# Kernel optimization log

Measured on AMD Instinct MI355X. Metric: run time of the kernel, lower is better.

Reference implementation:

```python
"""Two layers of a bidirectional hybrid encoder trunk.

Each layer (macaron + sandwich normalisation):
  x = x + 1/2 * post1(SwiGLU_1(pre1(x)))
  x = x +        post2(Mixer(pre2(x)))
  x = x + 1/2 * post3(SwiGLU_2(pre3(x)))
Mixer = Griffin-style parallel branches on the same normalised input:
  one combined input projection -> [B | C | h | q | k | v | gate logits]
  branch A: short gated conv  y_A = W_convout( B * conv3( C * h ) )  (centred depthwise width-3)
  branch B: differential attention (two softmax maps per head, weighted difference with learned lambda,
            per-head RMSNorm, (1 - lambda_init) scale), partial rotary (theta 5e5) on the first quarter
            of each q/k head dimension, bidirectional, swept over 128-query blocks; y_B = W_attnout(o)
  merge: m = sigmoid(g_A) * y_A + sigmoid(g_B) * y_B (per-channel gates from the input), out = W_o m.
Inputs: x (BATCH, SEQ, D_MODEL) float32 plus per-layer stacked parameters.
Output: (BATCH, SEQ, D_MODEL).
"""
import math
import jax, jax.numpy as jnp
from jax import lax

D_MODEL = 1024
BATCH = 8
SEQ = 2048
DEPTH = 2

CONV_WIDTH = D_MODEL
CONV_K = 3
HEAD_DIM = 64
V_HEAD_DIM = 2 * HEAD_DIM
N_DIFF_HEADS = D_MODEL // V_HEAD_DIM
QK_WIDTH = N_DIFF_HEADS * 2 * HEAD_DIM
ATTN_WIDTH = N_DIFF_HEADS * V_HEAD_DIM
ROT_DIM = HEAD_DIM // 4
ROPE_THETA = 500000.0
Q_BLOCK = 128
D_FF = ((8 * D_MODEL // 3 + 255) // 256) * 256
NORM_EPS = 1e-6
N_BRANCHES = 2
IN_WIDTH = 3 * CONV_WIDTH + 2 * QK_WIDTH + ATTN_WIDTH + N_BRANCHES * D_MODEL


def rmsnorm(x, w):
    xf = x.astype(jnp.float32)
    y = xf * lax.rsqrt(jnp.mean(xf * xf, axis=-1, keepdims=True) + NORM_EPS)
    return (y * w.astype(jnp.float32)).astype(x.dtype)


def swiglu(x, w13, w2):
    g, u = jnp.split(x @ w13, 2, axis=-1)
    return (jax.nn.silu(g) * u) @ w2


def rope_tables(seq_len):
    pos = jnp.arange(seq_len, dtype=jnp.float32)
    inv = ROPE_THETA ** (-jnp.arange(0, ROT_DIM, 2, dtype=jnp.float32) / ROT_DIM)
    ang = pos[:, None] * inv[None, :]
    return jnp.cos(ang), jnp.sin(ang)


def apply_partial_rope(t, cos, sin):
    c = cos[None, :, None, None, :].astype(t.dtype)
    s = sin[None, :, None, None, :].astype(t.dtype)
    half = ROT_DIM // 2
    t1 = t[..., :half]
    t2 = t[..., half:ROT_DIM]
    return jnp.concatenate([t1 * c - t2 * s, t2 * c + t1 * s, t[..., ROT_DIM:]], axis=-1)


def short_conv(u, w):
    up = jnp.pad(u, ((0, 0), (1, 1), (0, 0)))
    s = u.shape[1]
    return up[:, 0:s] * w[0] + up[:, 1:s + 1] * w[1] + up[:, 2:s + 2] * w[2]


def diff_attention(q, k, v, lam, lam_init, subln_w):
    b, s = q.shape[0], q.shape[1]
    nb = s // Q_BLOCK
    qb = q.reshape(b, nb, Q_BLOCK, N_DIFF_HEADS, 2, HEAD_DIM).transpose(1, 0, 3, 4, 2, 5)
    kt = k.transpose(0, 2, 3, 1, 4)
    vt = v.transpose(0, 2, 1, 3)
    scale = HEAD_DIM ** -0.5

    def block(qblk):
        sc = jnp.einsum('bhcqd,bhckd->bhcqk', qblk, kt).astype(jnp.float32) * scale
        p = jax.nn.softmax(sc, axis=-1)
        a = p[:, :, 0] - lam * p[:, :, 1]
        return jnp.einsum('bhqk,bhkd->bhqd', a.astype(vt.dtype), vt)

    o = lax.map(block, qb)
    o = o.transpose(1, 0, 3, 2, 4).reshape(b, s, N_DIFF_HEADS, V_HEAD_DIM)
    o = rmsnorm(o, subln_w) * (1.0 - lam_init)
    return o.reshape(b, s, ATTN_WIDTH)


def token_mixer(h, w_in, b_gate, conv_w, w_conv_out, w_attn_out, lam_vec, subln_w, w_o,
                lam_init, cos, sin):
    b, s = h.shape[0], h.shape[1]
    z = h @ w_in
    c0 = CONV_WIDTH
    q0 = 3 * c0
    idx = [c0, 2 * c0, q0, q0 + QK_WIDTH, q0 + 2 * QK_WIDTH, q0 + 2 * QK_WIDTH + ATTN_WIDTH]
    bg, cg, hc, q, k, v, gl = jnp.split(z, idx, axis=-1)
    y_conv = (bg * short_conv(cg * hc, conv_w)) @ w_conv_out
    q = apply_partial_rope(q.reshape(b, s, N_DIFF_HEADS, 2, HEAD_DIM), cos, sin)
    k = apply_partial_rope(k.reshape(b, s, N_DIFF_HEADS, 2, HEAD_DIM), cos, sin)
    v = v.reshape(b, s, N_DIFF_HEADS, V_HEAD_DIM)
    lv = lam_vec.astype(jnp.float32)
    lam = jnp.exp(jnp.sum(lv[0] * lv[1])) - jnp.exp(jnp.sum(lv[2] * lv[3])) + lam_init
    y_attn = diff_attention(q, k, v, lam, lam_init, subln_w) @ w_attn_out
    g_conv, g_attn = jnp.split(jax.nn.sigmoid(gl + b_gate), 2, axis=-1)
    return (g_conv * y_conv + g_attn * y_attn) @ w_o


def setup_inputs(seed: int = 0) -> dict:
    key = jax.random.key(seed)
    ks = jax.random.split(key, 14)
    nrm = jax.random.normal
    D = D_MODEL
    return {
        "x": nrm(ks[0], (BATCH, SEQ, D), jnp.float32),
        "w_in": nrm(ks[1], (DEPTH, D, IN_WIDTH), jnp.float32) * D ** -0.5,
        "b_gate": nrm(ks[2], (DEPTH, N_BRANCHES * D), jnp.float32) * 0.01,
        "conv_w": nrm(ks[3], (DEPTH, CONV_K, CONV_WIDTH), jnp.float32) * CONV_K ** -0.5,
        "w_conv_out": nrm(ks[4], (DEPTH, CONV_WIDTH, D), jnp.float32) * CONV_WIDTH ** -0.5,
        "w_attn_out": nrm(ks[5], (DEPTH, ATTN_WIDTH, D), jnp.float32) * ATTN_WIDTH ** -0.5,
        "lam_vec": nrm(ks[6], (DEPTH, 4, HEAD_DIM), jnp.float32) * 0.1,
        "subln_w": 1.0 + 0.02 * nrm(ks[7], (DEPTH, V_HEAD_DIM), jnp.float32),
        "w_o": nrm(ks[8], (DEPTH, D, D), jnp.float32) * D ** -0.5,
        "ffn1_w13": nrm(ks[9], (DEPTH, D, 2 * D_FF), jnp.float32) * D ** -0.5,
        "ffn1_w2": nrm(ks[10], (DEPTH, D_FF, D), jnp.float32) * D_FF ** -0.5,
        "ffn2_w13": nrm(ks[11], (DEPTH, D, 2 * D_FF), jnp.float32) * D ** -0.5,
        "ffn2_w2": nrm(ks[12], (DEPTH, D_FF, D), jnp.float32) * D_FF ** -0.5,
        "norm_w": 1.0 + 0.02 * nrm(ks[13], (DEPTH, 6, D), jnp.float32),
    }


def reference(x, w_in, b_gate, conv_w, w_conv_out, w_attn_out, lam_vec, subln_w, w_o,
              ffn1_w13, ffn1_w2, ffn2_w13, ffn2_w2, norm_w):
    cos, sin = rope_tables(x.shape[1])
    for l in range(DEPTH):
        nw = norm_w[l]
        lam_init = 0.8 - 0.6 * math.exp(-0.3 * l)
        x = x + 0.5 * rmsnorm(swiglu(rmsnorm(x, nw[0]), ffn1_w13[l], ffn1_w2[l]), nw[1])
        m = token_mixer(rmsnorm(x, nw[2]), w_in[l], b_gate[l], conv_w[l], w_conv_out[l],
                        w_attn_out[l], lam_vec[l], subln_w[l], w_o[l], lam_init, cos, sin)
        x = x + rmsnorm(m, nw[3])
        x = x + 0.5 * rmsnorm(swiglu(rmsnorm(x, nw[4]), ffn2_w13[l], ffn2_w2[l]), nw[5])
    return x
```

## Files before the change

### kernel.hip

```cpp
#include <hip/hip_runtime.h>
#include <hip/hip_cooperative_groups.h>
#include <cstdio>
namespace cg = cooperative_groups;
__device__ __forceinline__ int opaque_tid() { int t = threadIdx.x; asm volatile("" : "+v"(t)); return t; }
namespace pg8 {
#define PG8_LAS __attribute__((address_space(3)))
typedef unsigned short bf16_t;
typedef short bf16x8 __attribute__((ext_vector_type(8)));
typedef float f32x4 __attribute__((ext_vector_type(4)));
typedef unsigned u32x4 __attribute__((ext_vector_type(4)));
constexpr int BM = 256, BK = 64, HALF = 128, HTB = HALF * BK * 2  , STAGE_BYTES = 8 * HTB, NXCD = 8, WGM = 8;

__host__ __device__ __forceinline__ int lds_byte(int r, int c) { const int st = (r >> 4) * 2 + (c >> 5), rr = r & 15, cc = c & 31, ob = rr * 64 + cc * 2; return st * 1024 + (ob ^ (((ob >> 9) & 1) << 5)); }
__host__ __device__ __forceinline__ void stage_rc(int b, int& R, int& C) { const int st = b / 1024, sb = b % 1024, swz = sb ^ (((sb >> 9) & 1) << 5); R = (st >> 1) * 16 + swz / 64; C = (st & 1) * 32 + (swz % 64) / 2; }
__host__ __device__ __forceinline__ int perm32(int rho) { const int n = rho >> 4, i = rho & 15; return 8 * (i >> 2) + 4 * n + (i & 3); }

struct Unit { int pm, pn; };
struct Gemm { const bf16_t* A; const bf16_t* Bt; int M, N, K; };

struct StaticOrder {
    int nM, nN, nwg, G, c;
    __host__ __device__ void init(int M, int N, int G_, int c_) { nM = M / BM; nN = N / BM; nwg = nM * nN; G = G_; c = c_; }
    __host__ __device__ bool next(int i, Unit& u) const {
        const long L = (long)i * G + c; if (L >= nwg) return false;
        int wgid = (int)L; { const int q = nwg / NXCD, r = nwg % NXCD, xcd = wgid % NXCD, off = wgid / NXCD; wgid = (xcd < r ? xcd * (q + 1) : r * (q + 1) + (xcd - r) * q) + off; }
        const int nig = WGM * nN, gid = wgid / nig, fm = gid * WGM, gsz = (nM - fm) < WGM ? (nM - fm) : WGM;
        u.pm = fm + ((wgid % nig) % gsz); u.pn = (wgid % nig) / gsz; return true;
    }
    __device__ __forceinline__ void a_ready(const Unit&) const {}
    __device__ __forceinline__ void done(const Unit&) const {}
};
template <class Epi, class Sched, bool ALIGN_EPI = false, bool SP2 = false>
__device__ __forceinline__ void gemm_phase(PG8_LAS unsigned char* lds, const Gemm g, const Sched& S, const Epi& E) {
    const int tid = opaque_tid(), wid = __builtin_amdgcn_readfirstlane(tid >> 6), lane = tid & 63, wr = wid >> 2, wc = wid & 3, fr = lane & 15, fq = lane >> 4;
    const int K = g.K, nt = K / BK;
    unsigned voffA[2], voffB[2];
#pragma unroll
    for (int i = 0; i < 2; ++i) { int R, C; stage_rc(tid * 16 + i * 8192, R, C); const int Rb = Epi::PERM ? ((R & ~31) + perm32(R & 31)) : R;
        voffA[i] = (unsigned)(R * K + C) * 2u; voffB[i] = (unsigned)(Rb * K + C) * 2u; }
    const size_t kstep = (size_t)(BK * 2);
    const size_t hstep = (size_t)HALF * K * 2;
    const size_t tstep = 2 * hstep;
    const unsigned ldsw = (unsigned)wid * 1024u;
    const int aoff = lds_byte(wr * 64 + fr, fq * 8), boff = lds_byte(wc * 32 + fr, fq * 8);
#define PG8_SA(b, h) (((b) * 2 + (h)) * HTB)
#define PG8_SB(b, h) ((4 + (b) * 2 + (h)) * HTB)
#define PG8_STAGE(bufoff, gbase, voff) do { _Pragma("unroll") for (int _i = 0; _i < 2; ++_i) \
        __builtin_amdgcn_global_load_lds((const unsigned*)((const char*)(gbase) + (voff)[_i]), (PG8_LAS unsigned*)(lds + (bufoff) + ldsw + _i * 8192), 16, 0, 0); } while (0)
#define PG8_LDA(dst, b, h) do { _Pragma("unroll") for (int m = 0; m < 4; ++m) _Pragma("unroll") for (int k = 0; k < 2; ++k) dst[m][k] = *(const PG8_LAS bf16x8*)(lds + PG8_SA(b, h) + aoff + m * 2048 + k * 1024); } while (0)
#define PG8_LDB(dst, b, h) do { _Pragma("unroll") for (int n = 0; n < 2; ++n) _Pragma("unroll") for (int k = 0; k < 2; ++k) dst[n][k] = *(const PG8_LAS bf16x8*)(lds + PG8_SB(b, h) + boff + n * 2048 + k * 1024); } while (0)
#define PG8_MMA(ai, bj, At, Bt) do { __builtin_amdgcn_s_setprio(1); _Pragma("unroll") for (int m = 0; m < 4; ++m) _Pragma("unroll") for (int n = 0; n < 2; ++n) _Pragma("unroll") for (int k = 0; k < 2; ++k) \
        acc[ai][bj][m][n] = __builtin_amdgcn_mfma_f32_16x16x32_bf16(Bt[n][k], At[m][k], acc[ai][bj][m][n], 0, 0, 0); __builtin_amdgcn_s_setprio(0); } while (0)
#define PG8_WAIT_V(n) asm volatile("s_waitcnt vmcnt(" #n ")" ::: "memory")
#define PG8_WAIT_L(n) asm volatile("s_waitcnt lgkmcnt(" #n ")" ::: "memory")
#define PG8_BAR __builtin_amdgcn_s_barrier()
#define PG8_SCHED __builtin_amdgcn_sched_barrier(0)
    Unit cur, nxt; int ui = 0;
    if (!S.next(0, cur)) return;
    f32x4 acc[2][2][4][2];
#pragma unroll
    for (int a = 0; a < 2; ++a)
#pragma unroll
        for (int b = 0; b < 2; ++b)
#pragma unroll
            for (int m = 0; m < 4; ++m)
#pragma unroll
                for (int n = 0; n < 2; ++n) acc[a][b][m][n] = (f32x4){0.f, 0.f, 0.f, 0.f};
    bf16x8 At[4][2], B0[2][2], B1[2][2];
    const char* cA = (const char*)g.A + (size_t)cur.pm * tstep; const char* cB = (const char*)g.Bt + (size_t)cur.pn * tstep;
    S.a_ready(cur);
    if constexpr (SP2) {
        PG8_STAGE(PG8_SB(0, 0), cB, voffB); PG8_STAGE(PG8_SB(0, 1), cB + hstep, voffB); PG8_STAGE(PG8_SA(0, 0), cA, voffA); PG8_STAGE(PG8_SA(0, 1), cA + hstep, voffA);
        if (wr == 1) PG8_BAR;
        PG8_WAIT_V(2); PG8_BAR;
        PG8_STAGE(PG8_SB(1, 0), cB + kstep, voffB); PG8_STAGE(PG8_SA(1, 0), cA + kstep, voffA); PG8_STAGE(PG8_SB(1, 1), cB + hstep + kstep, voffB);
        PG8_WAIT_V(6); PG8_BAR;
    } else {
        PG8_STAGE(PG8_SB(0, 0), cB, voffB); PG8_STAGE(PG8_SA(0, 0), cA, voffA); PG8_STAGE(PG8_SB(0, 1), cB + hstep, voffB); PG8_STAGE(PG8_SA(0, 1), cA + hstep, voffA);
        if (wr == 1) PG8_BAR;
        PG8_WAIT_V(4); PG8_BAR;
        PG8_STAGE(PG8_SB(1, 0), cB + kstep, voffB); PG8_STAGE(PG8_SA(1, 0), cA + kstep, voffA); PG8_STAGE(PG8_SB(1, 1), cB + hstep + kstep, voffB);
        PG8_WAIT_V(6); PG8_BAR;
    }
    for (;;) {
        const bool has_next = S.next(ui + 1, nxt);
        const char* nA = has_next ? (const char*)g.A + (size_t)nxt.pm * tstep : cA; const char* nB = has_next ? (const char*)g.Bt + (size_t)nxt.pn * tstep : cB;
        for (int t = 0; t < nt; t += 2) {
            const bool last = (t == nt - 2);
            const char* a1 = cA + (size_t)(t + 1) * kstep;
            const char* a2 = last ? nA : cA + (size_t)(t + 2) * kstep; const char* b2 = last ? nB : cB + (size_t)(t + 2) * kstep;
            const char* a3 = a2 + kstep; const char* b3 = b2 + kstep;
            if (last && has_next) S.a_ready(nxt);
            if constexpr (SP2) {
            PG8_LDB(B0, 0, 0); PG8_LDB(B1, 0, 1); PG8_SCHED; PG8_LDA(At, 0, 0); PG8_STAGE(PG8_SA(1, 1), a1 + hstep, voffA);
            PG8_WAIT_V(8); PG8_WAIT_L(0); PG8_BAR; PG8_MMA(0, 0, At, B0); PG8_MMA(0, 1, At, B1); PG8_BAR; PG8_SCHED;
            PG8_LDA(At, 0, 1); PG8_STAGE(PG8_SB(0, 0), b2, voffB); PG8_STAGE(PG8_SB(0, 1), b2 + hstep, voffB); PG8_STAGE(PG8_SA(0, 0), a2, voffA);
            PG8_WAIT_V(8); PG8_WAIT_L(0); PG8_BAR; PG8_MMA(1, 0, At, B0); PG8_MMA(1, 1, At, B1); PG8_BAR; PG8_SCHED;
            PG8_LDB(B0, 1, 0); PG8_LDB(B1, 1, 1); PG8_SCHED; PG8_LDA(At, 1, 0); PG8_STAGE(PG8_SA(0, 1), a2 + hstep, voffA);
            PG8_WAIT_V(8); PG8_WAIT_L(0); PG8_BAR; PG8_MMA(0, 0, At, B0); PG8_MMA(0, 1, At, B1); PG8_BAR; PG8_SCHED;
            PG8_LDA(At, 1, 1); PG8_STAGE(PG8_SB(1, 0), b3, voffB); PG8_STAGE(PG8_SB(1, 1), b3 + hstep, voffB); PG8_STAGE(PG8_SA(1, 0), a3, voffA);
            PG8_WAIT_V(8); PG8_WAIT_L(0); PG8_BAR; PG8_MMA(1, 0, At, B0); PG8_MMA(1, 1, At, B1); PG8_BAR; PG8_SCHED;
            } else {
            PG8_LDB(B0, 0, 0); PG8_SCHED; PG8_LDA(At, 0, 0); PG8_STAGE(PG8_SA(1, 1), a1 + hstep, voffA);
            PG8_WAIT_L(8); PG8_BAR; PG8_WAIT_L(0); PG8_MMA(0, 0, At, B0); PG8_BAR; PG8_SCHED;
            PG8_LDB(B1, 0, 1); PG8_STAGE(PG8_SB(0, 0), b2, voffB);
            PG8_BAR; PG8_WAIT_L(0); PG8_MMA(0, 1, At, B1); PG8_BAR;
            PG8_LDA(At, 0, 1); PG8_STAGE(PG8_SA(0, 0), a2, voffA);
            PG8_BAR; PG8_WAIT_L(0); PG8_MMA(1, 0, At, B0); PG8_BAR; PG8_SCHED;
            PG8_STAGE(PG8_SB(0, 1), b2 + hstep, voffB);
            PG8_WAIT_V(6); PG8_BAR; PG8_MMA(1, 1, At, B1); PG8_BAR;
            PG8_LDB(B0, 1, 0); PG8_SCHED; PG8_LDA(At, 1, 0); PG8_STAGE(PG8_SA(0, 1), a2 + hstep, voffA);
            PG8_WAIT_L(8); PG8_BAR; PG8_WAIT_L(0); PG8_MMA(0, 0, At, B0); PG8_BAR; PG8_SCHED;
            PG8_LDB(B1, 1, 1); PG8_STAGE(PG8_SB(1, 0), b3, voffB);
            PG8_BAR; PG8_WAIT_L(0); PG8_MMA(0, 1, At, B1); PG8_BAR;
            PG8_LDA(At, 1, 1); PG8_STAGE(PG8_SA(1, 0), a3, voffA);
            PG8_BAR; PG8_WAIT_L(0); PG8_MMA(1, 0, At, B0); PG8_BAR; PG8_SCHED;
            PG8_STAGE(PG8_SB(1, 1), b3 + hstep, voffB);
            PG8_WAIT_V(6); PG8_BAR; PG8_MMA(1, 1, At, B1); PG8_BAR;
            }
        }
        if constexpr (ALIGN_EPI) { if (wr == 0) PG8_BAR; }
        if constexpr (!Epi::AFTER_DRAIN) { E(acc, cur, wr, wc, fr, fq); S.done(cur); }
        if (!has_next) break;
#pragma unroll
        for (int a = 0; a < 2; ++a)
#pragma unroll
            for (int b = 0; b < 2; ++b)
#pragma unroll
                for (int m = 0; m < 4; ++m)
#pragma unroll
                    for (int n = 0; n < 2; ++n) acc[a][b][m][n] = (f32x4){0.f, 0.f, 0.f, 0.f};
        cur = nxt; cA = nA; cB = nB; ++ui;
        if constexpr (ALIGN_EPI) { if (wr == 1) PG8_BAR; }
    }
    PG8_WAIT_V(0);
    if constexpr (!ALIGN_EPI) { if (wr == 0) PG8_BAR; }
    PG8_BAR;
    if constexpr (Epi::AFTER_DRAIN) { E.fused(acc, cur, wr, wc, fr, fq, lds, wid, lane); S.done(cur); }
#undef PG8_SA
#undef PG8_SB
#undef PG8_STAGE
#undef PG8_LDA
#undef PG8_LDB
#undef PG8_MMA
#undef PG8_WAIT_V
#undef PG8_WAIT_L
#undef PG8_BAR
#undef PG8_SCHED
}
typedef float f32x2 __attribute__((ext_vector_type(2)));
typedef unsigned u32x2v __attribute__((ext_vector_type(2)));
typedef __bf16 bf2_t __attribute__((ext_vector_type(2)));
__device__ __forceinline__ unsigned pk_bf16(float a, float b) { f32x2 v = {a, b}; bf2_t r = __builtin_convertvector(v, bf2_t); return __builtin_bit_cast(unsigned, r); }
__device__ __forceinline__ float bf_lo(unsigned w) { return __uint_as_float(w << 16); }
__device__ __forceinline__ float bf_hi(unsigned w) { return __uint_as_float(w & 0xffff0000u); }
__device__ __forceinline__ float sigmoidf_(float x) { return __builtin_amdgcn_rcpf(1.0f + __builtin_amdgcn_exp2f(-1.44269504f * x)); }

struct EpiF32 {
    static constexpr bool PERM = false, AFTER_DRAIN = false;
    float* C; int ldc;
    __device__ __forceinline__ void operator()(const f32x4 (&acc)[2][2][4][2], const Unit& u, int wr, int wc, int fr, int fq) const {
        const int row0 = u.pm * BM + wr * 64 + fr, col0 = u.pn * BM + wc * 32 + 4 * fq;
#pragma unroll
        for (int ai = 0; ai < 2; ++ai)
#pragma unroll
            for (int m = 0; m < 4; ++m) { float* rowp = C + (size_t)(row0 + ai * HALF + m * 16) * ldc + col0;
#pragma unroll
                for (int bj = 0; bj < 2; ++bj)
#pragma unroll
// ... 48 lines not shown
    const bf16_t* gl; int ldg; const float* bg; bf16_t* m1; bf16_t* mb; int ldc;
    __device__ __forceinline__ void operator()(const f32x4 (&acc)[2][2][4][2], const Unit& u, int wr, int wc, int fr, int fq) const {
        const int row0 = u.pm * BM + wr * 64 + fr, col0 = u.pn * BM + wc * 32 + 8 * fq;
#pragma unroll
        for (int bj = 0; bj < 2; ++bj) { const int col = col0 + bj * HALF;
            const f32x4 b0 = *(const f32x4*)(bg + col), b1 = *(const f32x4*)(bg + col + 4);
#pragma unroll
            for (int ai = 0; ai < 2; ++ai)
#pragma unroll
                for (int m = 0; m < 4; ++m) { const size_t row = (size_t)(row0 + ai * HALF + m * 16);
                    const u32x4 gw = *(const u32x4*)(gl + row * ldg + col);
                    f32x4 g0 = {bf_lo(gw.x), bf_hi(gw.x), bf_lo(gw.y), bf_hi(gw.y)}, g1 = {bf_lo(gw.z), bf_hi(gw.z), bf_lo(gw.w), bf_hi(gw.w)};
                    g0 += b0; g1 += b1; f32x4 v0 = acc[ai][bj][m][0], v1 = acc[ai][bj][m][1];
#pragma unroll
                    for (int j = 0; j < 4; ++j) { v0[j] *= sigmoidf_(g0[j]); v1[j] *= sigmoidf_(g1[j]); }
                    bf16_t* mp = m1 + row * ldc + col;
                    if (PASS == 2) { const u32x4 pw = *(const u32x4*)mp;
                        v0 += (f32x4){bf_lo(pw.x), bf_hi(pw.x), bf_lo(pw.y), bf_hi(pw.y)}; v1 += (f32x4){bf_lo(pw.z), bf_hi(pw.z), bf_lo(pw.w), bf_hi(pw.w)}; }
                    u32x4 w; w.x = pk_bf16(v0[0], v0[1]); w.y = pk_bf16(v0[2], v0[3]); w.z = pk_bf16(v1[0], v1[1]); w.w = pk_bf16(v1[2], v1[3]);
                    *(u32x4*)((PASS == 1 ? mp : mb + row * ldc + col)) = w; } }
    }
};
struct EpiNormRes {
    static constexpr bool PERM = false, AFTER_DRAIN = true;
    const float* xin; float* x; const float* wpost; float scale; const float* wpre; bf16_t* h; float* slots; unsigned* cnt; unsigned ex0;
    __device__ __forceinline__ void stats(const f32x4 (&v)[2][2][4][2], const Unit& u, int wr, int wc, int fr, int fq, PG8_LAS unsigned char* lds, int wid, int lane, unsigned ex) const {
        PG8_LAS float* P = (PG8_LAS float*)lds;
        PG8_LAS float* S = (PG8_LAS float*)(lds + 4096);
#pragma unroll
        for (int ai = 0; ai < 2; ++ai)
#pragma unroll
            for (int m = 0; m < 4; ++m) { float s = 0.f;
#pragma unroll
                for (int bj = 0; bj < 2; ++bj)
#pragma unroll
                    for (int n = 0; n < 2; ++n) { const f32x4 t = v[ai][bj][m][n]; s += (t[0] * t[0] + t[1] * t[1]) + (t[2] * t[2] + t[3] * t[3]); }
                s += __shfl_xor(s, 16); s += __shfl_xor(s, 32);
                if (fq == 0) P[(ai * HALF + wr * 64 + m * 16 + fr) * 4 + wc] = s; }
        asm volatile("s_waitcnt lgkmcnt(0)" ::: "memory"); __builtin_amdgcn_s_barrier(); asm volatile("" ::: "memory");
        const int row = wid * 32 + (lane & 31);
        float* slot = slots + ((size_t)(ex & 1u) * 16384 + (size_t)(u.pm * BM + row)) * 4;
        if (lane < 32) { const float tot = (P[row * 4 + 0] + P[row * 4 + 1]) + (P[row * 4 + 2] + P[row * 4 + 3]);
            __hip_atomic_store(slot + u.pn, tot, __ATOMIC_RELAXED, __HIP_MEMORY_SCOPE_AGENT); }
        asm volatile("s_waitcnt vmcnt(0)" ::: "memory");
        if (lane == 0) __hip_atomic_fetch_add(cnt + 64 * u.pm, 1u, __ATOMIC_RELAXED, __HIP_MEMORY_SCOPE_AGENT);
        if (wid == 0) { const unsigned want = 32u * (ex + 1u); unsigned spins = 0;
            while ((unsigned)__builtin_amdgcn_readfirstlane(__hip_atomic_load(cnt + 64 * u.pm, __ATOMIC_RELAXED, __HIP_MEMORY_SCOPE_AGENT)) < want) { __builtin_amdgcn_s_sleep(2); if (++spins > (1u << 22)) break; }
            __builtin_amdgcn_fence(__ATOMIC_ACQUIRE, "agent"); }
        asm volatile("s_waitcnt vmcnt(0) lgkmcnt(0)" ::: "memory"); __builtin_amdgcn_s_barrier(); asm volatile("" ::: "memory");
        if (lane < 32) { float q = 0.f;
#pragma unroll
            for (int t = 0; t < 4; ++t) q += __hip_atomic_load(slot + t, __ATOMIC_RELAXED, __HIP_MEMORY_SCOPE_AGENT);
            S[row] = __builtin_amdgcn_rsqf(q * (1.0f / 1024.0f) + 1e-6f); }
        asm volatile("s_waitcnt vmcnt(0) lgkmcnt(0)" ::: "memory"); __builtin_amdgcn_s_barrier(); asm volatile("" ::: "memory");
    }
    __device__ __forceinline__ void fused(f32x4 (&acc)[2][2][4][2], const Unit& u, int wr, int wc, int fr, int fq, PG8_LAS unsigned char* lds, int wid, int lane) const {
        const PG8_LAS float* S = (const PG8_LAS float*)(lds + 4096);
        const int col0 = u.pn * BM + wc * 32 + 4 * fq;
        stats(acc, u, wr, wc, fr, fq, lds, wid, lane, ex0);
#pragma unroll
        for (int ai = 0; ai < 2; ++ai)
#pragma unroll
            for (int m = 0; m < 4; ++m) { const int r = ai * HALF + wr * 64 + m * 16 + fr; const float rs = S[r] * scale; const size_t off = (size_t)(u.pm * BM + r) * 1024 + col0;
#pragma unroll
                for (int bj = 0; bj < 2; ++bj)
#pragma unroll
                    for (int n = 0; n < 2; ++n) { const f32x4 xv = *(const f32x4*)(xin + off + bj * HALF + n * 16); const f32x4 w = *(const f32x4*)(wpost + col0 + bj * HALF + n * 16);
                        const f32x4 o = xv + acc[ai][bj][m][n] * rs * w; acc[ai][bj][m][n] = o; *(f32x4*)(x + off + bj * HALF + n * 16) = o; }
                asm volatile("" : "+v"(acc[ai][0][m][0]), "+v"(acc[ai][0][m][1]), "+v"(acc[ai][1][m][0]), "+v"(acc[ai][1][m][1]));
                if (m & 1) asm volatile("" ::: "memory"); }
        if (h == nullptr) return;
        stats(acc, u, wr, wc, fr, fq, lds, wid, lane, ex0 + 1u);
#pragma unroll
        for (int ai = 0; ai < 2; ++ai)
#pragma unroll
            for (int m = 0; m < 4; ++m) { const int r = ai * HALF + wr * 64 + m * 16 + fr; const float rs = S[r]; const size_t off = (size_t)(u.pm * BM + r) * 1024 + col0;
#pragma unroll
                for (int bj = 0; bj < 2; ++bj)
#pragma unroll
                    for (int n = 0; n < 2; ++n) { const f32x4 w = *(const f32x4*)(wpre + col0 + bj * HALF + n * 16); const f32x4 o = acc[ai][bj][m][n] * rs * w;
                        u32x2v ov; ov.x = pk_bf16(o[0], o[1]); ov.y = pk_bf16(o[2], o[3]); *(u32x2v*)(h + off + bj * HALF + n * 16) = ov; } }
    }
};
}
#define LAS __attribute__((address_space(3)))
typedef unsigned short bf16_t;
typedef short bf16x8 __attribute__((ext_vector_type(8)));
typedef float f32x4 __attribute__((ext_vector_type(4)));
typedef float f32x16 __attribute__((ext_vector_type(16)));
typedef unsigned u32x4 __attribute__((ext_vector_type(4)));
typedef unsigned u32x2 __attribute__((ext_vector_type(2)));
using pg8::pk_bf16; using pg8::bf_lo; using pg8::bf_hi;

constexpr int MTOK = 16384, DM = 1024, SEQ = 2048, DFF = 2816, NTHR = 512;
constexpr int LDS_BYTES = 131072 + 16;
constexpr float EPS = 1e-6f;
constexpr size_t OFF_W13A = 0, OFF_W2A = 11534336, OFF_W13B = 17301504, OFF_W2B = 28835840, OFF_WIN = 34603008, OFF_WCO = 51380224, OFF_WAO = 53477376, OFF_WO = 55574528;
constexpr size_t OFF_HB = 57671680, OFF_TAB = OFF_HB + 33554432, OFF_RB = OFF_TAB + 131072;
constexpr size_t OFF_AB = OFF_RB, OFF_YF1 = OFF_RB + 92274688;
constexpr size_t OFF_TCH = OFF_RB, OFF_BB = OFF_RB + 33554432;
constexpr int QK_LD = 2048 + 128, VT_LD = 16384 + 128;
constexpr size_t OFF_QK = OFF_RB, OFF_VT = OFF_QK + (size_t)MTOK * QK_LD * 2, OFF_GL = OFF_VT + (size_t)1024 * VT_LD * 2, OFF_CB = OFF_GL + 67108864;
constexpr size_t OFF_M1 = OFF_QK, OFF_MB = OFF_VT, OFF_YF2 = OFF_GL, OFF_OB = OFF_HB;
constexpr size_t OFF_BAR = OFF_CB + 33554432;
constexpr size_t OFF_CNT = OFF_BAR + 16384;
constexpr size_t OFF_CEN = OFF_CNT + 16384;
constexpr size_t OFF_SLOT = OFF_CEN + 4096;
constexpr size_t WS_NEED = OFF_SLOT + 524288;

struct Params {
    const float* x; const float* w_in; const float* b_gate; const float* conv_w; const float* w_conv_out; const float* w_attn_out; const float* lam_vec; const float* subln_w;
    const float* w_o; const float* ffn1_w13; const float* ffn1_w2; const float* ffn2_w13; const float* ffn2_w2; const float* norm_w; float* out; unsigned char* ws;
};

typedef const __attribute__((address_space(4))) Params* KPtr_;
__device__ __forceinline__ void convert_weights(KPtr_ kp, int l, int t0, int t1, int bi, int nb) {
    Params p; p.ffn1_w13 = kp->ffn1_w13; p.ffn1_w2 = kp->ffn1_w2; p.ffn2_w13 = kp->ffn2_w13; p.ffn2_w2 = kp->ffn2_w2; p.w_in = kp->w_in; p.w_conv_out = kp->w_conv_out; p.w_attn_out = kp->w_attn_out; p.w_o = kp->w_o; unsigned char* ws = kp->ws;
    const int tid = opaque_tid(), n = tid & 63, kq = tid >> 6;
    for (int t = t0 + bi; t < t1; t += nb) {
        const float* src; bf16_t* dst; int K, ld, mode, tl;
        if (t < 352)       { tl = t;        src = p.ffn1_w13 + (size_t)l * 1024 * 5632; dst = (bf16_t*)(ws + OFF_W13A); K = 1024; ld = 5632; mode = 1; }
        else if (t < 528)  { tl = t - 352;  src = p.ffn1_w2 + (size_t)l * 2816 * 1024;  dst = (bf16_t*)(ws + OFF_W2A);  K = 2816; ld = 1024; mode = 0; }
        else if (t < 880)  { tl = t - 528;  src = p.ffn2_w13 + (size_t)l * 1024 * 5632; dst = (bf16_t*)(ws + OFF_W13B); K = 1024; ld = 5632; mode = 1; }
        else if (t < 1056) { tl = t - 880;  src = p.ffn2_w2 + (size_t)l * 2816 * 1024;  dst = (bf16_t*)(ws + OFF_W2B);  K = 2816; ld = 1024; mode = 0; }
        else if (t < 1568) { tl = t - 1056; src = p.w_in + (size_t)l * 1024 * 8192;     dst = (bf16_t*)(ws + OFF_WIN);  K = 1024; ld = 8192; mode = 2; }
        else if (t < 1632) { tl = t - 1568; src = p.w_conv_out + (size_t)l * 1048576;   dst = (bf16_t*)(ws + OFF_WCO);  K = 1024; ld = 1024; mode = 0; }
        else if (t < 1696) { tl = t - 1632; src = p.w_attn_out + (size_t)l * 1048576;   dst = (bf16_t*)(ws + OFF_WAO);  K = 1024; ld = 1024; mode = 0; }
        else               { tl = t - 1696; src = p.w_o + (size_t)l * 1048576;          dst = (bf16_t*)(ws + OFF_WO);   K = 1024; ld = 1024; mode = 0; }
        const int KT = K / 256, nb = tl / KT, kb = tl % KT, n0 = nb * 64; int src0 = n0;
        if (mode == 1) { const int pn = n0 >> 8, bj = (n0 >> 7) & 1, jj = n0 & 127; src0 = bj * DFF + pn * 128 + jj; }
        if (mode == 2) {
            if (n0 < 2048) { const int pn = n0 >> 8, bj = (n0 >> 7) & 1, jj = n0 & 127; src0 = 1024 + bj * 1024 + pn * 128 + jj; }
            else if (n0 < 3072) src0 = n0 - 2048;
            else src0 = (n0 < 5120) ? n0 : (n0 < 7168 ? n0 + 1024 : n0 - 2048); }
        const int k0 = kb * 256 + kq * 32;
        const float* sp = src + (size_t)k0 * ld + src0 + n;
        float v[32];
#pragma unroll
        for (int j = 0; j < 32; ++j) v[j] = sp[(size_t)j * ld];
        bf16_t* dp = dst + (size_t)(n0 + n) * K + k0;
#pragma unroll
        for (int q = 0; q < 4; ++q) { u32x4 w; w.x = pk_bf16(v[8 * q], v[8 * q + 1]); w.y = pk_bf16(v[8 * q + 2], v[8 * q + 3]); w.z = pk_bf16(v[8 * q + 4], v[8 * q + 5]); w.w = pk_bf16(v[8 * q + 6], v[8 * q + 7]);
            *(u32x4*)(dp + 8 * q) = w; }
    }
}
__device__ __forceinline__ void rope_tables(float* cs, float* sn) {
    for (int i = blockIdx.x * NTHR + opaque_tid(); i < SEQ * 8; i += gridDim.x * NTHR) {
        const int pos = i >> 3, j = i & 7;
        const float inv = (float)pow(500000.0, -(double)j / 8.0);
        const float ang = (float)pos * inv;
        cs[i] = (float)cos((double)ang); sn[i] = (float)sin((double)ang);
    }
}

__device__ __forceinline__ float sum16(float v) { v += __shfl_xor(v, 8); v += __shfl_xor(v, 4); v += __shfl_xor(v, 2); v += __shfl_xor(v, 1); return v; }
template <int MODE> __device__ __forceinline__ void row_phase(const float* xin, float* x, const bf16_t* y, const float* wpost, float scale, const float* wpre, bf16_t* h) {
    const int tid = opaque_tid(), lane = tid & 63, wid = tid >> 6, sub = lane >> 4, l16 = lane & 15;
    for (int row = (blockIdx.x * 8 + wid) * 4 + sub; row < MTOK; row += gridDim.x * 32) {
        const size_t ro = (size_t)row * DM + l16 * 4;
        f32x4 xv[16];
        if (MODE == 0 || MODE == 3) {
#pragma unroll
            for (int i = 0; i < 16; ++i) xv[i] = *(const f32x4*)(xin + ro + i * 64);
        } else {
            f32x4 yv[16]; float ss = 0.f;
#pragma unroll
// ... 180 lines not shown
#define XB_TMO      128
#define XB_XCNT(j)  (256  + 64 * (j))
#define XB_XSUB(j)  (1280 + 64 * (j))
#define XB_XGEN(j)  (2304 + 64 * (j))
#define XB_TOP      3328
#define XB_TOPGEN   3392
#define XCD_BAR_WORDS 3456
#define XB_SPIN_CAP (1u << 18)

__device__ __forceinline__ unsigned xb_ld(unsigned* p)              { return __hip_atomic_load(p, __ATOMIC_RELAXED, __HIP_MEMORY_SCOPE_AGENT); }
__device__ __forceinline__ unsigned xb_add(unsigned* p, unsigned v) { return __hip_atomic_fetch_add(p, v, __ATOMIC_RELAXED, __HIP_MEMORY_SCOPE_AGENT); }
__device__ __forceinline__ unsigned xb_xcc_id() { return (unsigned)__builtin_amdgcn_s_getreg((3 << 11) | 20) & 0xFu; }
#define XB_SPIN(cond, bar) do { unsigned _sp = 0; while (cond) { __builtin_amdgcn_s_sleep(1); \
    if ((++_sp & 255u) == 0u) { if (xb_ld(&(bar)[XB_TMO])) break; if (_sp > XB_SPIN_CAP) { atomicAdd(&(bar)[XB_TMO], 1u); break; } } } } while (0)

struct XcdBarrier {
    unsigned* bar; unsigned x;
    volatile LAS unsigned* st;
};

__device__ __forceinline__ XcdBarrier xcd_barrier_post(unsigned* bar, volatile LAS unsigned* st) {
    XcdBarrier b; b.bar = bar; b.x = xb_xcc_id(); b.st = st;
    if (threadIdx.x == 0) (void)xb_add(&bar[XB_XCNT(b.x)], 1u);
    return b;
}
__device__ __forceinline__ void xcd_barrier_complete(unsigned* bar, unsigned x, unsigned& nloc, unsigned& nx) {
    const unsigned G = gridDim.x * gridDim.y * gridDim.z;
    unsigned sum, cnt, mine, sp = 0u;
    for (;;) {
        sum = 0u; cnt = 0u; mine = 0u;
#pragma unroll
        for (unsigned j = 0; j < 16; ++j) { const unsigned c = xb_ld(&bar[XB_XCNT(j)]); sum += c; cnt += (c > 0u) ? 1u : 0u; mine = (j == x) ? c : mine; }
        if (sum == G) break;
        __builtin_amdgcn_s_sleep(1);
        if ((++sp & 255u) == 0u) { if (xb_ld(&bar[XB_TMO])) break; if (sp > XB_SPIN_CAP) { atomicAdd(&bar[XB_TMO], 1u); break; } }
    }
    nloc = mine > 0u ? mine : 1u; nx = cnt > 0u ? cnt : 1u;
}

__device__ __forceinline__ void xcd_barrier(const XcdBarrier& b) {
    asm volatile("s_waitcnt vmcnt(0)" ::: "memory");
    __syncthreads();
    if (threadIdx.x == 0) {
        unsigned* bar = b.bar;
        __builtin_amdgcn_s_waitcnt(0);
        unsigned nloc = b.st[0], nx = b.st[1];
        if (nloc == 0u) { xcd_barrier_complete(bar, b.x, nloc, nx); b.st[0] = nloc; b.st[1] = nx; }
        const unsigned old = xb_add(&bar[XB_XSUB(b.x)], 1u);
        const unsigned gen = old / nloc;
        if (old + 1u == (gen + 1u) * nloc) {
            __builtin_amdgcn_fence(__ATOMIC_RELEASE, "agent");
            asm volatile("s_waitcnt vmcnt(0)" ::: "memory");
            const unsigned og = xb_add(&bar[XB_TOP], 1u);
            const unsigned tg = og / nx;
            if (og + 1u == (tg + 1u) * nx) xb_add(&bar[XB_TOPGEN], 1u);
            else XB_SPIN(xb_ld(&bar[XB_TOPGEN]) == tg, bar);
            __builtin_amdgcn_fence(__ATOMIC_ACQUIRE, "agent");
            xb_add(&bar[XB_XGEN(b.x)], 1u);
            asm volatile("s_waitcnt vmcnt(0)" ::: "memory");
        } else {
            XB_SPIN(xb_ld(&bar[XB_XGEN(b.x)]) == gen, bar);
            __builtin_amdgcn_fence(__ATOMIC_ACQUIRE, "agent");
            asm volatile("s_waitcnt vmcnt(0)" ::: "memory");
        }
    }
    __syncthreads();
}
#ifndef REP_GEMM
#define REP_GEMM 1
#endif
#ifndef REP_ATTN
#define REP_ATTN 1
#endif
#ifndef REP_CONV
#define REP_CONV 1
#endif
#ifndef REP_CVT
#define REP_CVT 1
#endif
#ifndef REP_SYNC
#define REP_SYNC 1
#endif
#define GSYNC() do { for (int rep_ = 0; rep_ < REP_SYNC; ++rep_) xcd_barrier(bar); } while (0)
template <class Epi> __device__ __forceinline__ void run_gemm_(LAS unsigned char* lds, const bf16_t* A, const bf16_t* Bt, int M, int N, int K, const Epi& E, int vcb) {
    pg8::Gemm g{A, Bt, M, N, K}; pg8::StaticOrder S; S.init(M, N, (int)gridDim.x, vcb);
    for (int rep = 0; rep < REP_GEMM; ++rep) pg8::gemm_phase<Epi, pg8::StaticOrder, !Epi::AFTER_DRAIN, true>(lds, g, S, E);
}

typedef const __attribute__((address_space(4))) Params* KPtr;
__device__ __forceinline__ KPtr kparams() { KPtr kp = (KPtr)__builtin_amdgcn_kernarg_segment_ptr(); asm volatile("" : "+s"(kp)); return kp; }
#define WSP(T, off) ((T*)(kparams()->ws + (off)))
__device__ __forceinline__ int vcb_read(LAS unsigned char* lds) { unsigned off = 131072u + 8u; asm volatile("" : "+v"(off)); return (int)__builtin_amdgcn_readfirstlane(*(volatile LAS unsigned*)(lds + off)); }
#define VCB() vcb_read(lds)
#define run_gemm(...) run_gemm_(__VA_ARGS__, VCB())
template <bool fusedn> __global__ void __launch_bounds__(NTHR) fwd_megakernel(Params p_unused) {
    extern __shared__ __attribute__((aligned(16))) unsigned char smem[];
    cg::grid_group grid = cg::this_grid();
    LAS unsigned char* lds = (LAS unsigned char*)smem;
    if (threadIdx.x < 4) ((LAS unsigned*)(lds + 131072))[threadIdx.x] = 0u;
    __syncthreads();
    const XcdBarrier bar = xcd_barrier_post(WSP(unsigned, OFF_BAR), (volatile LAS unsigned*)(lds + 131072));
    if (threadIdx.x == 0) { unsigned* cen = WSP(unsigned, OFF_CEN); ((volatile LAS unsigned*)(lds + 131072))[3] = __hip_atomic_fetch_add(cen + 64 * bar.x, 1u, __ATOMIC_RELAXED, __HIP_MEMORY_SCOPE_AGENT); }

    { const KPtr kp = kparams(); for (int rep = 0; rep < REP_CVT; ++rep) convert_weights(kp, 0, 0, 528, (int)blockIdx.x, (int)gridDim.x); }
    rope_tables(WSP(float, OFF_TAB), WSP(float, OFF_TAB) + SEQ * 8);
    { const KPtr kp = kparams(); if constexpr (fusedn) row_phase<3>(kp->x, nullptr, nullptr, nullptr, 0.f, kp->norm_w, WSP(bf16_t, OFF_HB)); else row_phase<0>(kp->x, kp->out, nullptr, nullptr, 0.f, kp->norm_w, WSP(bf16_t, OFF_HB)); }
    grid.sync();
    if (threadIdx.x == 0) { unsigned* cen = WSP(unsigned, OFF_CEN); const unsigned per = gridDim.x >> 3; bool ok = (gridDim.x & 7u) == 0u && bar.x < 8u;
        for (int j = 0; j < 8; ++j) ok = ok && (__hip_atomic_load(cen + 64 * j, __ATOMIC_RELAXED, __HIP_MEMORY_SCOPE_AGENT) == per);
        volatile LAS unsigned* w = (volatile LAS unsigned*)(lds + 131072); w[2] = ok ? (w[3] * 8u + bar.x) : blockIdx.x; }
    __syncthreads();
    for (int l = 0; l < 2; ++l) {
        run_gemm(lds, WSP(bf16_t, OFF_HB), WSP(bf16_t, OFF_W13A), MTOK, 2 * DFF, DM, pg8::EpiGlu<true>{WSP(bf16_t, OFF_AB), DFF});
        { const int rem = 1408 % (int)gridDim.x, vc = VCB(); const KPtr kp = kparams();
          if (rem == 0) convert_weights(kp, l, 528, 1760, vc, (int)gridDim.x); else if (vc >= rem) convert_weights(kp, l, 528, 1760, vc - rem, (int)gridDim.x - rem); }
        GSYNC();
        if constexpr (fusedn) { const KPtr kp = kparams(); const float* nw = kp->norm_w + (size_t)l * 6 * DM;
            run_gemm(lds, WSP(bf16_t, OFF_AB), WSP(bf16_t, OFF_W2A), MTOK, DM, DFF, pg8::EpiNormRes{l == 0 ? kp->x : kp->out, kp->out, nw + DM, 0.5f, nw + 2 * DM, WSP(bf16_t, OFF_HB), WSP(float, OFF_SLOT), WSP(unsigned, OFF_CNT), (unsigned)(l * 6)}); }
        else { run_gemm(lds, WSP(bf16_t, OFF_AB), WSP(bf16_t, OFF_W2A), MTOK, DM, DFF, pg8::EpiBf16{WSP(bf16_t, OFF_YF1), DM, 0, nullptr, 0, nullptr, nullptr, 0}); GSYNC();
            const KPtr kp = kparams(); const float* nw = kp->norm_w + (size_t)l * 6 * DM; row_phase<1>(nullptr, kp->out, WSP(bf16_t, OFF_YF1), nw + DM, 0.5f, nw + 2 * DM, WSP(bf16_t, OFF_HB)); }
        GSYNC();
        run_gemm(lds, WSP(bf16_t, OFF_HB), WSP(bf16_t, OFF_WIN), MTOK, 2048, DM, pg8::EpiGlu<false>{WSP(bf16_t, OFF_TCH), DM});
        run_gemm(lds, WSP(bf16_t, OFF_HB), WSP(bf16_t, OFF_WIN) + (size_t)2048 * DM, MTOK, 1024, DM, pg8::EpiBf16{WSP(bf16_t, OFF_BB), DM, 0, nullptr, 0, nullptr, nullptr, 0});
        GSYNC();
        for (int rep = 0; rep < REP_CONV; ++rep) conv_phase(WSP(bf16_t, OFF_TCH), WSP(bf16_t, OFF_BB), kparams()->conv_w + (size_t)l * 3 * DM, WSP(bf16_t, OFF_CB));
        GSYNC();
        run_gemm(lds, WSP(bf16_t, OFF_HB), WSP(bf16_t, OFF_WIN) + (size_t)3072 * DM, MTOK, 4096, DM, pg8::EpiBf16{WSP(bf16_t, OFF_QK), QK_LD, 8, WSP(bf16_t, OFF_GL), 8, WSP(float, OFF_TAB), WSP(float, OFF_TAB) + SEQ * 8, 2048});
        run_gemm(lds, WSP(bf16_t, OFF_WIN) + (size_t)7168 * DM, WSP(bf16_t, OFF_HB), DM, MTOK, DM, pg8::EpiBf16{WSP(bf16_t, OFF_VT), VT_LD, 0, nullptr, 0, nullptr, nullptr, 0});
        GSYNC();
        { const KPtr kp = kparams(); const float lam_init = 0.8f - 0.6f * expf(-0.3f * (float)l);
          for (int rep = 0; rep < REP_ATTN; ++rep) attn_phase(lds, WSP(bf16_t, OFF_QK), WSP(bf16_t, OFF_VT), WSP(bf16_t, OFF_OB), kp->lam_vec + (size_t)l * 256, kp->subln_w + (size_t)l * 128, lam_init, VCB()); }
        GSYNC();
        run_gemm(lds, WSP(bf16_t, OFF_CB), WSP(bf16_t, OFF_WCO), MTOK, DM, DM, pg8::EpiGate<1>{WSP(bf16_t, OFF_GL), 2048, kparams()->b_gate + (size_t)l * 2048, WSP(bf16_t, OFF_M1), WSP(bf16_t, OFF_MB), DM});
        run_gemm(lds, WSP(bf16_t, OFF_OB), WSP(bf16_t, OFF_WAO), MTOK, DM, DM, pg8::EpiGate<2>{WSP(bf16_t, OFF_GL) + 1024, 2048, kparams()->b_gate + (size_t)l * 2048 + 1024, WSP(bf16_t, OFF_M1), WSP(bf16_t, OFF_MB), DM});
        GSYNC();
        if constexpr (fusedn) { const KPtr kp = kparams(); const float* nw = kp->norm_w + (size_t)l * 6 * DM;
            run_gemm(lds, WSP(bf16_t, OFF_MB), WSP(bf16_t, OFF_WO), MTOK, DM, DM, pg8::EpiNormRes{kp->out, kp->out, nw + 3 * DM, 1.0f, nw + 4 * DM, WSP(bf16_t, OFF_HB), WSP(float, OFF_SLOT), WSP(unsigned, OFF_CNT), (unsigned)(l * 6 + 2)}); }
        else { run_gemm(lds, WSP(bf16_t, OFF_MB), WSP(bf16_t, OFF_WO), MTOK, DM, DM, pg8::EpiBf16{WSP(bf16_t, OFF_YF2), DM, 0, nullptr, 0, nullptr, nullptr, 0}); GSYNC();
            const KPtr kp = kparams(); const float* nw = kp->norm_w + (size_t)l * 6 * DM; row_phase<1>(nullptr, kp->out, WSP(bf16_t, OFF_YF2), nw + 3 * DM, 1.0f, nw + 4 * DM, WSP(bf16_t, OFF_HB)); }
        GSYNC();
        run_gemm(lds, WSP(bf16_t, OFF_HB), WSP(bf16_t, OFF_W13B), MTOK, 2 * DFF, DM, pg8::EpiGlu<true>{WSP(bf16_t, OFF_AB), DFF});
        if (l == 0) { const int rem = 1408 % (int)gridDim.x, vc = VCB(); const KPtr kp = kparams();
          if (rem == 0) convert_weights(kp, 1, 0, 528, vc, (int)gridDim.x); else if (vc >= rem) convert_weights(kp, 1, 0, 528, vc - rem, (int)gridDim.x - rem); }
        GSYNC();
        if constexpr (fusedn) { const KPtr kp = kparams(); const float* nw = kp->norm_w + (size_t)l * 6 * DM;
            run_gemm(lds, WSP(bf16_t, OFF_AB), WSP(bf16_t, OFF_W2B), MTOK, DM, DFF, pg8::EpiNormRes{kp->out, kp->out, nw + 5 * DM, 0.5f, nw + 6 * DM, l == 0 ? WSP(bf16_t, OFF_HB) : nullptr, WSP(float, OFF_SLOT), WSP(unsigned, OFF_CNT), (unsigned)(l * 6 + 4)}); }
        else { run_gemm(lds, WSP(bf16_t, OFF_AB), WSP(bf16_t, OFF_W2B), MTOK, DM, DFF, pg8::EpiBf16{WSP(bf16_t, OFF_YF1), DM, 0, nullptr, 0, nullptr, nullptr, 0}); GSYNC();
            const KPtr kp = kparams(); const float* nw = kp->norm_w + (size_t)l * 6 * DM;
            if (l == 0) row_phase<1>(nullptr, kp->out, WSP(bf16_t, OFF_YF1), nw + 5 * DM, 0.5f, nw + 6 * DM, WSP(bf16_t, OFF_HB));
            else row_phase<2>(nullptr, kp->out, WSP(bf16_t, OFF_YF1), nw + 5 * DM, 0.5f, nullptr, nullptr); }
        if (l == 0) GSYNC();
    }
}

extern "C" void kernel_launch(void* const* d_in, const int* in_sizes, int n_in, void* d_out, int out_size, void* d_ws, size_t ws_size, hipStream_t stream) {
    static int grid_blocks = 0; static const void* kfn = nullptr;
    if (grid_blocks == 0) {
        if (ws_size < WS_NEED) { fprintf(stderr, "kernel_launch: workspace too small: %zu < %zu\n", ws_size, (size_t)WS_NEED); grid_blocks = -1; return; }
        int dev = 0, cus = 0, per_cu = 0;
        (void)hipGetDevice(&dev);
        (void)hipDeviceGetAttribute(&cus, hipDeviceAttributeMultiprocessorCount, dev);
        kfn = (cus == 256) ? (const void*)fwd_megakernel<true> : (const void*)fwd_megakernel<false>;
        if (hipFuncSetAttribute((const void*)kfn, hipFuncAttributeMaxDynamicSharedMemorySize, LDS_BYTES) != hipSuccess) { fprintf(stderr, "kernel_launch: hipFuncSetAttribute failed\n"); grid_blocks = -1; return; }
        if (hipOccupancyMaxActiveBlocksPerMultiprocessor(&per_cu, (const void*)kfn, NTHR, LDS_BYTES) != hipSuccess || per_cu < 1) { fprintf(stderr, "kernel_launch: occupancy query failed (%d)\n", per_cu); grid_blocks = -1; return; }
        grid_blocks = cus * 1;
        fprintf(stderr, "kernel_launch: cus %d per_cu %d grid %d ws %zu\n", cus, per_cu, grid_blocks, ws_size);
    }
    if (grid_blocks < 0) return;
    if (hipMemsetAsync((char*)d_ws + OFF_BAR, 0, 32768 + 4096, stream) != hipSuccess) { fprintf(stderr, "kernel_launch: memset failed\n"); return; }
    Params p{};
    p.x = (const float*)d_in[0]; p.w_in = (const float*)d_in[1]; p.b_gate = (const float*)d_in[2]; p.conv_w = (const float*)d_in[3]; p.w_conv_out = (const float*)d_in[4];
    p.w_attn_out = (const float*)d_in[5]; p.lam_vec = (const float*)d_in[6]; p.subln_w = (const float*)d_in[7]; p.w_o = (const float*)d_in[8];
    p.ffn1_w13 = (const float*)d_in[9]; p.ffn1_w2 = (const float*)d_in[10]; p.ffn2_w13 = (const float*)d_in[11]; p.ffn2_w2 = (const float*)d_in[12]; p.norm_w = (const float*)d_in[13];
    p.out = (float*)d_out; p.ws = (unsigned char*)d_ws;
    void* args[] = {&p};
    hipError_t e = hipLaunchCooperativeKernel((const void*)kfn, dim3(grid_blocks), dim3(NTHR), args, LDS_BYTES, stream);
    if (e != hipSuccess) fprintf(stderr, "cooperative launch failed: %s (grid %d)\n", hipGetErrorString(e), grid_blocks);
}
```

Before: 2.681 ms.

## Merge back-to-back independent GEMMs into single tile-scheduled phases

Back-to-back GEMMs sharing an input or phase are combined into one persistent-GEMM pass: the T/B projections become one wider N=3072 GEMM with a split epilogue, QK and V^T projections use a dual-order scheduler over both tile sets, and the two gated output GEMMs are merged the same way in the fused-norm path. This removes pipeline drain/refill between consecutive GEMMs and evens out tail-wave imbalance across workgroups. It adds per-unit selection of base pointers and a branch in the epilogue, which may cost registers or code size.

Result: no change. 2.654 ms, median of 2 (-1.0%).

```diff
diff --git a/kernel.hip b/kernel.hip
--- a/kernel.hip
+++ b/kernel.hip
@@ -15,14 +15,16 @@
 __host__ __device__ __forceinline__ void stage_rc(int b, int& R, int& C) { const int st = b / 1024, sb = b % 1024, swz = sb ^ (((sb >> 9) & 1) << 5); R = (st >> 1) * 16 + swz / 64; C = (st & 1) * 32 + (swz % 64) / 2; }
 __host__ __device__ __forceinline__ int perm32(int rho) { const int n = rho >> 4, i = rho & 15; return 8 * (i >> 2) + 4 * n + (i & 3); }
 
-struct Unit { int pm, pn; };
-struct Gemm { const bf16_t* A; const bf16_t* Bt; int M, N, K; };
+struct Unit { int pm, pn, sel; };
+struct Gemm { const bf16_t* A; const bf16_t* Bt; int M, N, K; const bf16_t* A2; const bf16_t* Bt2; };
 
 struct StaticOrder {
     int nM, nN, nwg, G, c;
     __host__ __device__ void init(int M, int N, int G_, int c_) { nM = M / BM; nN = N / BM; nwg = nM * nN; G = G_; c = c_; }
-    __host__ __device__ bool next(int i, Unit& u) const {
-        const long L = (long)i * G + c; if (L >= nwg) return false;
+    __host__ __device__ bool next(int i, Unit& u) const { return map((long)i * G + c, u); }
+    __host__ __device__ bool map(long L, Unit& u) const {
+        if (L >= nwg) return false;
+        u.sel = 0;
         int wgid = (int)L; { const int q = nwg / NXCD, r = nwg % NXCD, xcd = wgid % NXCD, off = wgid / NXCD; wgid = (xcd < r ? xcd * (q + 1) : r * (q + 1) + (xcd - r) * q) + off; }
         const int nig = WGM * nN, gid = wgid / nig, fm = gid * WGM, gsz = (nM - fm) < WGM ? (nM - fm) : WGM;
         u.pm = fm + ((wgid % nig) % gsz); u.pn = (wgid % nig) / gsz; return true;
@@ -30,6 +32,16 @@
     __device__ __forceinline__ void a_ready(const Unit&) const {}
     __device__ __forceinline__ void done(const Unit&) const {}
 };
+struct DualOrder {
+    StaticOrder s0, s1; int G, c;
+    __host__ __device__ void init(int M0, int N0, int M1, int N1, int G_, int c_) { s0.init(M0, N0, G_, c_); s1.init(M1, N1, G_, c_); G = G_; c = c_; }
+    __host__ __device__ bool next(int i, Unit& u) const {
+        long L = (long)i * G + c; if (L < s0.nwg) return s0.map(L, u);
+        L -= s0.nwg; if (!s1.map(L, u)) return false; u.sel = 1; return true; }
+    __device__ __forceinline__ void a_ready(const Unit&) const {}
+    __device__ __forceinline__ void done(const Unit&) const {}
+};
+
 template <class Epi, class Sched, bool ALIGN_EPI = false, bool SP2 = false>
 __device__ __forceinline__ void gemm_phase(PG8_LAS unsigned char* lds, const Gemm g, const Sched& S, const Epi& E) {
     const int tid = opaque_tid(), wid = __builtin_amdgcn_readfirstlane(tid >> 6), lane = tid & 63, wr = wid >> 2, wc = wid & 3, fr = lane & 15, fq = lane >> 4;
@@ -67,7 +79,7 @@
 #pragma unroll
                 for (int n = 0; n < 2; ++n) acc[a][b][m][n] = (f32x4){0.f, 0.f, 0.f, 0.f};
     bf16x8 At[4][2], B0[2][2], B1[2][2];
-    const char* cA = (const char*)g.A + (size_t)cur.pm * tstep; const char* cB = (const char*)g.Bt + (size_t)cur.pn * tstep;
+    const char* cA = (const char*)(cur.sel ? g.A2 : g.A) + (size_t)cur.pm * tstep; const char* cB = (const char*)(cur.sel ? g.Bt2 : g.Bt) + (size_t)cur.pn * tstep;
     S.a_ready(cur);
     if constexpr (SP2) {
         PG8_STAGE(PG8_SB(0, 0), cB, voffB); PG8_STAGE(PG8_SB(0, 1), cB + hstep, voffB); PG8_STAGE(PG8_SA(0, 0), cA, voffA); PG8_STAGE(PG8_SA(0, 1), cA + hstep, voffA);
@@ -84,7 +96,7 @@
     }
     for (;;) {
         const bool has_next = S.next(ui + 1, nxt);
-        const char* nA = has_next ? (const char*)g.A + (size_t)nxt.pm * tstep : cA; const char* nB = has_next ? (const char*)g.Bt + (size_t)nxt.pn * tstep : cB;
+        const char* nA = has_next ? (const char*)(nxt.sel ? g.A2 : g.A) + (size_t)nxt.pm * tstep : cA; const char* nB = has_next ? (const char*)(nxt.sel ? g.Bt2 : g.Bt) + (size_t)nxt.pn * tstep : cB;
         for (int t = 0; t < nt; t += 2) {
             const bool last = (t == nt - 2);
             const char* a1 = cA + (size_t)(t + 1) * kstep;
@@ -299,6 +311,20 @@
                         u32x2v ov; ov.x = pk_bf16(o[0], o[1]); ov.y = pk_bf16(o[2], o[3]); *(u32x2v*)(h + off + bj * HALF + n * 16) = ov; } }
     }
 };
+template <class E0, class E1> struct EpiSplitN {
+    static constexpr bool PERM = E0::PERM, AFTER_DRAIN = false;
+    static_assert(E0::PERM == E1::PERM && !E0::AFTER_DRAIN && !E1::AFTER_DRAIN, "composite epilogue parts must agree");
+    E0 e0; E1 e1; int split;
+    __device__ __forceinline__ void operator()(const f32x4 (&acc)[2][2][4][2], const Unit& u, int wr, int wc, int fr, int fq) const {
+        if (u.pn < split) e0(acc, u, wr, wc, fr, fq); else { Unit v = u; v.pn -= split; e1(acc, v, wr, wc, fr, fq); } }
+};
+template <class E0, class E1> struct EpiSel {
+    static constexpr bool PERM = E0::PERM, AFTER_DRAIN = false;
+    static_assert(E0::PERM == E1::PERM && !E0::AFTER_DRAIN && !E1::AFTER_DRAIN, "composite epilogue parts must agree");
+    E0 e0; E1 e1;
+    __device__ __forceinline__ void operator()(const f32x4 (&acc)[2][2][4][2], const Unit& u, int wr, int wc, int fr, int fq) const {
+        if (u.sel) e1(acc, u, wr, wc, fr, fq); else e0(acc, u, wr, wc, fr, fq); }
+};
 }
 #define LAS __attribute__((address_space(3)))
 typedef unsigned short bf16_t;
@@ -645,8 +671,12 @@
 #define REP_SYNC 1
 #endif
 #define GSYNC() do { for (int rep_ = 0; rep_ < REP_SYNC; ++rep_) xcd_barrier(bar); } while (0)
+template <class Epi> __device__ __forceinline__ void run_gemm2_(LAS unsigned char* lds, const bf16_t* A0, const bf16_t* B0, int M0, int N0, const bf16_t* A1, const bf16_t* B1, int M1, int N1, int K, const Epi& E, int vcb) {
+    pg8::Gemm g{A0, B0, M0, N0, K, A1, B1}; pg8::DualOrder S; S.init(M0, N0, M1, N1, (int)gridDim.x, vcb);
+    for (int rep = 0; rep < REP_GEMM; ++rep) pg8::gemm_phase<Epi, pg8::DualOrder, true, true>(lds, g, S, E);
+}
 template <class Epi> __device__ __forceinline__ void run_gemm_(LAS unsigned char* lds, const bf16_t* A, const bf16_t* Bt, int M, int N, int K, const Epi& E, int vcb) {
-    pg8::Gemm g{A, Bt, M, N, K}; pg8::StaticOrder S; S.init(M, N, (int)gridDim.x, vcb);
+    pg8::Gemm g{A, Bt, M, N, K, nullptr, nullptr}; pg8::StaticOrder S; S.init(M, N, (int)gridDim.x, vcb);
     for (int rep = 0; rep < REP_GEMM; ++rep) pg8::gemm_phase<Epi, pg8::StaticOrder, !Epi::AFTER_DRAIN, true>(lds, g, S, E);
 }
 
@@ -656,6 +686,7 @@
 __device__ __forceinline__ int vcb_read(LAS unsigned char* lds) { unsigned off = 131072u + 8u; asm volatile("" : "+v"(off)); return (int)__builtin_amdgcn_readfirstlane(*(volatile LAS unsigned*)(lds + off)); }
 #define VCB() vcb_read(lds)
 #define run_gemm(...) run_gemm_(__VA_ARGS__, VCB())
+#define run_gemm2(...) run_gemm2_(__VA_ARGS__, VCB())
 template <bool fusedn> __global__ void __launch_bounds__(NTHR) fwd_megakernel(Params p_unused) {
     extern __shared__ __attribute__((aligned(16))) unsigned char smem[];
     cg::grid_group grid = cg::this_grid();
@@ -683,19 +714,25 @@
         else { run_gemm(lds, WSP(bf16_t, OFF_AB), WSP(bf16_t, OFF_W2A), MTOK, DM, DFF, pg8::EpiBf16{WSP(bf16_t, OFF_YF1), DM, 0, nullptr, 0, nullptr, nullptr, 0}); GSYNC();
             const KPtr kp = kparams(); const float* nw = kp->norm_w + (size_t)l * 6 * DM; row_phase<1>(nullptr, kp->out, WSP(bf16_t, OFF_YF1), nw + DM, 0.5f, nw + 2 * DM, WSP(bf16_t, OFF_HB)); }
         GSYNC();
-        run_gemm(lds, WSP(bf16_t, OFF_HB), WSP(bf16_t, OFF_WIN), MTOK, 2048, DM, pg8::EpiGlu<false>{WSP(bf16_t, OFF_TCH), DM});
-        run_gemm(lds, WSP(bf16_t, OFF_HB), WSP(bf16_t, OFF_WIN) + (size_t)2048 * DM, MTOK, 1024, DM, pg8::EpiBf16{WSP(bf16_t, OFF_BB), DM, 0, nullptr, 0, nullptr, nullptr, 0});
+        { typedef pg8::EpiSplitN<pg8::EpiGlu<false>, pg8::EpiBf16> EpiTB;
+          run_gemm(lds, WSP(bf16_t, OFF_HB), WSP(bf16_t, OFF_WIN), MTOK, 3072, DM, EpiTB{pg8::EpiGlu<false>{WSP(bf16_t, OFF_TCH), DM}, pg8::EpiBf16{WSP(bf16_t, OFF_BB), DM, 0, nullptr, 0, nullptr, nullptr, 0}, 8}); }
         GSYNC();
         for (int rep = 0; rep < REP_CONV; ++rep) conv_phase(WSP(bf16_t, OFF_TCH), WSP(bf16_t, OFF_BB), kparams()->conv_w + (size_t)l * 3 * DM, WSP(bf16_t, OFF_CB));
         GSYNC();
-        run_gemm(lds, WSP(bf16_t, OFF_HB), WSP(bf16_t, OFF_WIN) + (size_t)3072 * DM, MTOK, 4096, DM, pg8::EpiBf16{WSP(bf16_t, OFF_QK), QK_LD, 8, WSP(bf16_t, OFF_GL), 8, WSP(float, OFF_TAB), WSP(float, OFF_TAB) + SEQ * 8, 2048});
-        run_gemm(lds, WSP(bf16_t, OFF_WIN) + (size_t)7168 * DM, WSP(bf16_t, OFF_HB), DM, MTOK, DM, pg8::EpiBf16{WSP(bf16_t, OFF_VT), VT_LD, 0, nullptr, 0, nullptr, nullptr, 0});
+        { typedef pg8::EpiSel<pg8::EpiBf16, pg8::EpiBf16> EpiQV;
+          run_gemm2(lds, WSP(bf16_t, OFF_HB), WSP(bf16_t, OFF_WIN) + (size_t)3072 * DM, MTOK, 4096, WSP(bf16_t, OFF_WIN) + (size_t)7168 * DM, WSP(bf16_t, OFF_HB), DM, MTOK, DM,
+                    EpiQV{pg8::EpiBf16{WSP(bf16_t, OFF_QK), QK_LD, 8, WSP(bf16_t, OFF_GL), 8, WSP(float, OFF_TAB), WSP(float, OFF_TAB) + SEQ * 8, 2048},
+                          pg8::EpiBf16{WSP(bf16_t, OFF_VT), VT_LD, 0, nullptr, 0, nullptr, nullptr, 0}}); }
         GSYNC();
         { const KPtr kp = kparams(); const float lam_init = 0.8f - 0.6f * expf(-0.3f * (float)l);
           for (int rep = 0; rep < REP_ATTN; ++rep) attn_phase(lds, WSP(bf16_t, OFF_QK), WSP(bf16_t, OFF_VT), WSP(bf16_t, OFF_OB), kp->lam_vec + (size_t)l * 256, kp->subln_w + (size_t)l * 128, lam_init, VCB()); }
         GSYNC();
-        run_gemm(lds, WSP(bf16_t, OFF_CB), WSP(bf16_t, OFF_WCO), MTOK, DM, DM, pg8::EpiGate<1>{WSP(bf16_t, OFF_GL), 2048, kparams()->b_gate + (size_t)l * 2048, WSP(bf16_t, OFF_M1), WSP(bf16_t, OFF_MB), DM});
-        run_gemm(lds, WSP(bf16_t, OFF_OB), WSP(bf16_t, OFF_WAO), MTOK, DM, DM, pg8::EpiGate<2>{WSP(bf16_t, OFF_GL) + 1024, 2048, kparams()->b_gate + (size_t)l * 2048 + 1024, WSP(bf16_t, OFF_M1), WSP(bf16_t, OFF_MB), DM});
+        { const KPtr kp = kparams(); const float* bgp = kp->b_gate + (size_t)l * 2048;
+          const pg8::EpiGate<1> e1{WSP(bf16_t, OFF_GL), 2048, bgp, WSP(bf16_t, OFF_M1), WSP(bf16_t, OFF_MB), DM};
+          const pg8::EpiGate<2> e2{WSP(bf16_t, OFF_GL) + 1024, 2048, bgp + 1024, WSP(bf16_t, OFF_M1), WSP(bf16_t, OFF_MB), DM};
+          if constexpr (fusedn) { typedef pg8::EpiSel<pg8::EpiGate<1>, pg8::EpiGate<2>> EpiG;
+              run_gemm2(lds, WSP(bf16_t, OFF_CB), WSP(bf16_t, OFF_WCO), MTOK, DM, WSP(bf16_t, OFF_OB), WSP(bf16_t, OFF_WAO), MTOK, DM, DM, EpiG{e1, e2}); }
+          else { run_gemm(lds, WSP(bf16_t, OFF_CB), WSP(bf16_t, OFF_WCO), MTOK, DM, DM, e1); run_gemm(lds, WSP(bf16_t, OFF_OB), WSP(bf16_t, OFF_WAO), MTOK, DM, DM, e2); } }
         GSYNC();
         if constexpr (fusedn) { const KPtr kp = kparams(); const float* nw = kp->norm_w + (size_t)l * 6 * DM;
             run_gemm(lds, WSP(bf16_t, OFF_MB), WSP(bf16_t, OFF_WO), MTOK, DM, DM, pg8::EpiNormRes{kp->out, kp->out, nw + 3 * DM, 1.0f, nw + 4 * DM, WSP(bf16_t, OFF_HB), WSP(float, OFF_SLOT), WSP(unsigned, OFF_CNT), (unsigned)(l * 6 + 2)}); }
```
